# Kernel optimization log

Measured on AMD Instinct MI355X. Metric: run time of the kernel, lower is better.

Reference implementation:

```python
"""Hybrid decoder trunk: 4 interleaved layers (MLA, RWKV-7, MLA, RWKV-7), each a single SiLU-gated mixer sub-layer with a 4-head memory cross-attention head group.

Inputs:  x (BATCH, SEQ, D_MODEL) float32, mem (BATCH, 256, D_MODEL) float32,
         positions (BATCH, SEQ) int32 plus per-layer parameters.
Output:  (BATCH, SEQ, D_MODEL) float32, after the final RMSNorm.
"""
import jax
import jax.numpy as jnp
from jax import lax

D_MODEL = 1024
BATCH = 4
SEQ = 8192
DEPTH = 4

N_MEM = 256
X_HEADS = 4
X_HEAD_DIM = 128
X_WIDTH = X_HEADS * X_HEAD_DIM
MLA_HEADS = 12
QK_NOPE = 128
QK_ROPE = 64
V_HEAD = 128
Q_LORA = 384
KV_LORA = 256
ROPE_THETA = 10000.0
MIX_WIDTH = MLA_HEADS * V_HEAD
INNER = MIX_WIDTH + X_WIDTH
RWKV_HEAD = 64
RWKV_HEADS = MIX_WIDTH // RWKV_HEAD
DECAY_LORA = 64
ICLR_LORA = 64
GN_EPS = 64e-5
NORM_EPS = 1e-6
Q_BLOCK = 128
N_MIXERS = 2
N_MLA = (DEPTH + 1) // 2
N_RWKV = DEPTH // 2
MLA_IN = Q_LORA + KV_LORA + QK_ROPE + X_WIDTH + INNER
RWKV_SHIFT = 3 * MIX_WIDTH + DECAY_LORA + ICLR_LORA
RWKV_IN = RWKV_SHIFT + X_WIDTH + INNER


def split_cols(u, sizes):
    out, start = [], 0
    for n in sizes:
        out.append(u[..., start:start + n])
        start += n
    return out


def rmsnorm(x, g):
    xf = x.astype(jnp.float32)
    y = xf * lax.rsqrt(jnp.mean(xf * xf, axis=-1, keepdims=True) + NORM_EPS)
    return (y * g.astype(jnp.float32)).astype(x.dtype)


def rope_tables(positions):
    inv_freq = ROPE_THETA ** (-jnp.arange(0, QK_ROPE, 2, dtype=jnp.float32) / QK_ROPE)
    ang = positions.astype(jnp.float32)[..., None] * inv_freq
    return jnp.cos(ang), jnp.sin(ang)


def apply_rope(x, cos, sin):
    cos = cos.astype(x.dtype)
    sin = sin.astype(x.dtype)
    x1, x2 = x[..., 0::2], x[..., 1::2]
    return jnp.stack([x1 * cos - x2 * sin, x1 * sin + x2 * cos], axis=-1).reshape(x.shape)


def causal_block_attention(q_nope, q_rope, k_nope, k_rope, v):
    B, S, H, _ = q_nope.shape
    n_blocks = S // Q_BLOCK
    scale = (QK_NOPE + QK_ROPE) ** -0.5
    key_idx = jnp.arange(S)

    def to_blocks(t):
        return jnp.moveaxis(t.reshape(B, n_blocks, Q_BLOCK, *t.shape[2:]), 1, 0)

    def one_block(args):
        qn, qr, blk = args
        s = (jnp.einsum('bqhd,bkhd->bhqk', qn, k_nope)
             + jnp.einsum('bqhr,bkr->bhqk', qr, k_rope)).astype(jnp.float32) * scale
        q_idx = blk * Q_BLOCK + jnp.arange(Q_BLOCK)
        s = jnp.where(key_idx[None, :] <= q_idx[:, None], s, -jnp.inf)
        p = jax.nn.softmax(s, axis=-1).astype(v.dtype)
        return jnp.einsum('bhqk,bkhd->bqhd', p, v)

    out = lax.map(one_block, (to_blocks(q_nope), to_blocks(q_rope), jnp.arange(n_blocks)))
    return jnp.moveaxis(out, 0, 1).reshape(B, S, H * V_HEAD)


def mla_mixer(c_q, c_kv, k_rope_raw, cos, sin, q_norm_g, kv_norm_g, w_uq, w_ukv):
    B, S, _ = c_q.shape
    q = (rmsnorm(c_q, q_norm_g) @ w_uq).reshape(B, S, MLA_HEADS, QK_NOPE + QK_ROPE)
    q_nope = q[..., :QK_NOPE]
    q_rope = apply_rope(q[..., QK_NOPE:], cos[:, :, None, :], sin[:, :, None, :])
    kv = (rmsnorm(c_kv, kv_norm_g) @ w_ukv).reshape(B, S, MLA_HEADS, QK_NOPE + V_HEAD)
    k_nope, v = kv[..., :QK_NOPE], kv[..., QK_NOPE:]
    k_rope = apply_rope(k_rope_raw, cos, sin)
    return causal_block_attention(q_nope, q_rope, k_nope, k_rope, v)


def rwkv7_scan(r, w, k, v, kk, a):
    B, S, H, N = r.shape

    def step(state, inp):
        r_t, w_t, k_t, v_t, kk_t, a_t = inp
        sa = jnp.einsum('bhvk,bhk->bhv', state, -kk_t)
        state = (state * w_t[:, :, None, :]
                 + sa[..., None] * (kk_t * a_t)[:, :, None, :]
                 + v_t[..., None] * k_t[:, :, None, :])
        return state, jnp.einsum('bhvk,bhk->bhv', state, r_t)

    xs = tuple(jnp.moveaxis(t, 1, 0) for t in (r, w, k, v, kk, a))
    _, y = lax.scan(step, jnp.zeros((B, H, N, N), jnp.float32), xs)
    return jnp.moveaxis(y, 0, 1)


def rwkv7_mixer(u_shift, mu, w0, w2, a0, a2, k_k, k_a, r_k, gn_w, gn_b):
    B, S, _ = u_shift.shape
    f32 = jnp.float32
    u = u_shift.astype(f32)
    u_prev = jnp.pad(u[:, :-1], ((0, 0), (1, 0), (0, 0)))
    u = u + (u_prev - u) * mu.astype(f32)
    r, k, v, wd, ad = split_cols(u, (MIX_WIDTH, MIX_WIDTH, MIX_WIDTH, DECAY_LORA, ICLR_LORA))
    w = -jax.nn.softplus(-(w0.astype(f32) + jnp.tanh(wd) @ w2.astype(f32))) - 0.5
    decay = jnp.exp(-jnp.exp(w))
    a = jax.nn.sigmoid(a0.astype(f32) + ad @ a2.astype(f32))

    def heads(t):
        return t.reshape(B, S, RWKV_HEADS, RWKV_HEAD)

    kk = heads(k * k_k.astype(f32))
    kk = kk / jnp.maximum(jnp.linalg.norm(kk, axis=-1, keepdims=True), 1e-12)
    k = k * (1.0 + (a - 1.0) * k_a.astype(f32))
    r, decay, k, v, a = heads(r), heads(decay), heads(k), heads(v), heads(a)
    y = rwkv7_scan(r, decay, k, v, kk, a)
    mean = jnp.mean(y, axis=-1, keepdims=True)
    var = jnp.mean(jnp.square(y - mean), axis=-1, keepdims=True)
    y = (y - mean) * lax.rsqrt(var + GN_EPS)
    y = y * gn_w.astype(f32).reshape(RWKV_HEADS, RWKV_HEAD) + gn_b.astype(f32).reshape(RWKV_HEADS, RWKV_HEAD)
    bonus = jnp.sum(r * k * r_k.astype(f32).reshape(RWKV_HEADS, RWKV_HEAD), axis=-1, keepdims=True) * v
    return (y + bonus).reshape(B, S, MIX_WIDTH).astype(u_shift.dtype)


def memory_attention(q, mem_k, mem_v):
    B, S = q.shape[:2]
    s = jnp.einsum('bshd,bmhd->bhsm', q, mem_k).astype(jnp.float32) * X_HEAD_DIM ** -0.5
    p = jax.nn.softmax(s, axis=-1).astype(mem_v.dtype)
    return jnp.einsum('bhsm,bmhd->bshd', p, mem_v).reshape(B, S, X_WIDTH)


def setup_inputs(seed: int = 0) -> dict:
    key = jax.random.key(seed)
    ks = iter(jax.random.split(key, 32))

    def nrm(shape, scale):
        return scale * jax.random.normal(next(ks), shape, jnp.float32)

    def gain(shape):
        return 1.0 + nrm(shape, 0.02)

    def unif(shape, lo, hi):
        return jax.random.uniform(next(ks), shape, jnp.float32, lo, hi)

    x = nrm((BATCH, SEQ, D_MODEL), 1.0)
    mem = nrm((BATCH, N_MEM, D_MODEL), 1.0)
    offset = jax.random.randint(next(ks), (BATCH, 1), 0, 4096, dtype=jnp.int32)
    positions = (offset + jnp.arange(SEQ, dtype=jnp.int32)[None, :]).astype(jnp.int32)
    return {
        'x': x,
        'mem': mem,
        'positions': positions,
        'norm_g': gain((DEPTH, D_MODEL)),
        'mem_norm_g': gain((DEPTH, D_MODEL)),
        'w_mem_kv': nrm((DEPTH, D_MODEL, 2 * X_WIDTH), D_MODEL ** -0.5),
        'w_in_mla': nrm((N_MLA, D_MODEL, MLA_IN), D_MODEL ** -0.5),
        'mla_q_norm_g': gain((N_MLA, Q_LORA)),
        'mla_kv_norm_g': gain((N_MLA, KV_LORA)),
        'mla_w_uq': nrm((N_MLA, Q_LORA, MLA_HEADS * (QK_NOPE + QK_ROPE)), Q_LORA ** -0.5),
        'mla_w_ukv': nrm((N_MLA, KV_LORA, MLA_HEADS * (QK_NOPE + V_HEAD)), KV_LORA ** -0.5),
        'w_in_rwkv': nrm((N_RWKV, D_MODEL, RWKV_IN), D_MODEL ** -0.5),
        'rwkv_mu': unif((N_RWKV, RWKV_SHIFT), 0.0, 1.0),
        'rwkv_w0': unif((N_RWKV, MIX_WIDTH), -6.0, -1.0),
        'rwkv_w2': nrm((N_RWKV, DECAY_LORA, MIX_WIDTH), 0.1 * DECAY_LORA ** -0.5),
        'rwkv_a0': nrm((N_RWKV, MIX_WIDTH), 0.1),
        'rwkv_a2': nrm((N_RWKV, ICLR_LORA, MIX_WIDTH), 0.1 * ICLR_LORA ** -0.5),
        'rwkv_k_k': 0.85 + nrm((N_RWKV, MIX_WIDTH), 0.02),
        'rwkv_k_a': gain((N_RWKV, MIX_WIDTH)),
        'rwkv_r_k': nrm((N_RWKV, MIX_WIDTH), 0.1),
        'rwkv_gn_w': gain((N_RWKV, MIX_WIDTH)),
        'rwkv_gn_b': nrm((N_RWKV, MIX_WIDTH), 0.02),
        'w_out': nrm((DEPTH, INNER, D_MODEL), INNER ** -0.5),
        'final_g': gain((D_MODEL,)),
    }


def reference(x, mem, positions, norm_g, mem_norm_g, w_mem_kv, w_in_mla, mla_q_norm_g,
              mla_kv_norm_g, mla_w_uq, mla_w_ukv, w_in_rwkv, rwkv_mu, rwkv_w0, rwkv_w2,
              rwkv_a0, rwkv_a2, rwkv_k_k, rwkv_k_a, rwkv_r_k, rwkv_gn_w, rwkv_gn_b,
              w_out, final_g):
    B, S, _ = x.shape
    M = mem.shape[1]
    cos, sin = rope_tables(positions)
    for i in range(DEPTH):
        h = rmsnorm(x, norm_g[i])
        m = rmsnorm(mem, mem_norm_g[i])
        mem_k, mem_v = split_cols(m @ w_mem_kv[i], (X_WIDTH, X_WIDTH))
        mem_k = mem_k.reshape(B, M, X_HEADS, X_HEAD_DIM)
        mem_v = mem_v.reshape(B, M, X_HEADS, X_HEAD_DIM)
        j = i // N_MIXERS
        if i % N_MIXERS == 0:
            u = h @ w_in_mla[j]
            c_q, c_kv, k_rope_raw, q_mem, gate = split_cols(
                u, (Q_LORA, KV_LORA, QK_ROPE, X_WIDTH, INNER))
            mix = mla_mixer(c_q, c_kv, k_rope_raw, cos, sin, mla_q_norm_g[j],
                            mla_kv_norm_g[j], mla_w_uq[j], mla_w_ukv[j])
        else:
            u = h @ w_in_rwkv[j]
            u_shift, q_mem, gate = split_cols(u, (RWKV_SHIFT, X_WIDTH, INNER))
            mix = rwkv7_mixer(u_shift, rwkv_mu[j], rwkv_w0[j], rwkv_w2[j], rwkv_a0[j],
                              rwkv_a2[j], rwkv_k_k[j], rwkv_k_a[j], rwkv_r_k[j],
                              rwkv_gn_w[j], rwkv_gn_b[j])
        mem_out = memory_attention(q_mem.reshape(B, S, X_HEADS, X_HEAD_DIM), mem_k, mem_v)
        y = jnp.concatenate([mix, mem_out], axis=-1) * jax.nn.silu(gate)
        x = x + y @ w_out[i]
    return rmsnorm(x, final_g)
```

## Files before the change

### kernel.hip

```cpp
#include <hip/hip_runtime.h>
#include <hip/hip_cooperative_groups.h>
#include <cstdio>
#include <cstring>
namespace cg = cooperative_groups;

#define PROBE_MASK 0
#define EXTRA_SYNCS 0
#define HYP1 0
#define HYP2 0
#define HYP3 0
#define HYP4 0
#define HYP5 0
#ifndef MULTI_LAUNCH
#define MULTI_LAUNCH 0
#endif

#define DI __device__ __forceinline__
typedef unsigned short u16;
typedef __attribute__((ext_vector_type(8))) short bf16x8;
typedef __attribute__((ext_vector_type(16))) float f32x16;
typedef __attribute__((ext_vector_type(2))) __bf16 bf2_t;
typedef __attribute__((ext_vector_type(2))) float f2_t;
typedef __attribute__((ext_vector_type(4))) unsigned u32x4;
typedef __attribute__((ext_vector_type(2))) unsigned u32x2;
// ... 144 lines not shown
}

DI void phase_norm(const Params& p, int L, int c) {
  const int tid = otid(), w = tid >> 6, lane = tid & 63;
  const bool rw = L & 1;
  const float* xs = (L == 0) ? p.x : p.out;
  u16* H = (u16*)(p.ws + OFF_H);
  for (int lr = blockIdx.x * 4 + w; lr < TC; lr += gridDim.x * 4) {
    int gt = gtok(rw, c, lr);
    rms_row_bf16(xs + (size_t)gt * 1024, p.norm_g + L * 1024, H + (size_t)lr * 1024, lane);
  }
}

DI void phase_final_norm(const Params& p, bool dry) {
  const int tid = otid(), w = tid >> 6, lane = tid & 63;
  for (int row = blockIdx.x * 4 + w; row < 32768; row += gridDim.x * 4) {
    float* xr = p.out + (size_t)row * 1024;
    float4 v[4]; float ss = 0.f;
#pragma unroll
    for (int i = 0; i < 4; ++i) { v[i] = *(const float4*)(xr + i * 256 + lane * 4); ss += v[i].x * v[i].x + v[i].y * v[i].y + v[i].z * v[i].z + v[i].w * v[i].w; }
    ss = wave_sum(ss);
    float rs = rsqrtf(ss * (1.f / 1024.f) + 1e-6f);
#pragma unroll
    for (int i = 0; i < 4; ++i) {
      float4 gg = *(const float4*)(p.final_g + i * 256 + lane * 4);
      float4 o; o.x = v[i].x * rs * gg.x; o.y = v[i].y * rs * gg.y; o.z = v[i].z * rs * gg.z; o.w = v[i].w * rs * gg.w;
      if (!dry) *(float4*)(xr + i * 256 + lane * 4) = o;
    }
  }
}

template <int TJ, bool SWAP, class Epi>
DI void gemm_phase(const u16* __restrict__ A, size_t strideAz, int lda, const u16* __restrict__ Bt, size_t strideBz, int ldb,
                   int Z, int Mt, int Nt, int GM, int K, char* smem, const Epi& epi) {
  constexpr int BN = 64 * TJ;
  constexpr int NB = BN / 32;
  const int tid = otid(), w = tid >> 6, lane = tid & 63, r = lane & 31, h = lane >> 5;
  const int wm = w >> 1, wn = w & 1;
  u16* As = (u16*)smem;
  u16* Bs = As + 2 * 256 * 72;
  const int G = gridDim.x, per = Mt * Nt, total = Z * per;
  const int lrow = tid >> 3, lcc = (tid & 7) * 8;
  const int nk = K >> 6;
  for (int base = 0; base < total; base += G) {
    const int t = blockIdx.x;
    const int q = base + (((G & 7) == 0) ? ((t & 7) * (G >> 3) + (t >> 3)) : t);
    if (q >= total) continue;
    const int z = q / per, qq = q - z * per;
    const int grp = qq / (GM * Nt), within = qq - grp * GM * Nt;
    const int mt = grp * GM + (within % GM), nt = within / GM;
    const int mta = (HYP1 && epi.dry) ? 0 : mt, nta = (HYP1 && epi.dry) ? 0 : nt;
    const u16* Ag = A + z * strideAz + (size_t)(mta * 256 + lrow) * lda + lcc;
    const u16* Bg = Bt + z * strideBz + (size_t)(nta * BN + lrow) * ldb + lcc;
    u32x4 ra[8], rb[NB];
    f32x16 acc[4][TJ];
#pragma unroll
    for (int i = 0; i < 4; ++i)
#pragma unroll
      for (int j = 0; j < TJ; ++j)
#pragma unroll
        for (int e = 0; e < 16; ++e) acc[i][j][e] = 0.f;
    __syncthreads();
#pragma unroll
    for (int i = 0; i < 8; ++i) ra[i] = *(const u32x4*)(Ag + (size_t)(32 * i) * lda);
#pragma unroll
    for (int i = 0; i < NB; ++i) rb[i] = *(const u32x4*)(Bg + (size_t)(32 * i) * ldb);
#pragma unroll
    for (int i = 0; i < 8; ++i) *(u32x4*)(As + (lrow + 32 * i) * 72 + lcc) = ra[i];
#pragma unroll
    for (int i = 0; i < NB; ++i) *(u32x4*)(Bs + (lrow + 32 * i) * 72 + lcc) = rb[i];
#pragma unroll
    for (int i = 0; i < 8; ++i) ra[i] = *(const u32x4*)(Ag + (size_t)(32 * i) * lda + 64);
#pragma unroll
    for (int i = 0; i < NB; ++i) rb[i] = *(const u32x4*)(Bg + (size_t)(32 * i) * ldb + 64);
    __syncthreads();
    for (int kt2 = 0; kt2 < nk; kt2 += 2) {
#pragma unroll
      for (int u = 0; u < 2; ++u) {
        const int kt = kt2 + u;
        const u16* as = As + u * 256 * 72 + (128 * wm + r) * 72 + 8 * h;
        const u16* bs = Bs + u * BN * 72 + (32 * TJ * wn + r) * 72 + 8 * h;
        bf16x8 af[2][4], bfr[2][TJ];
#pragma unroll
        for (int i = 0; i < 4; ++i) af[0][i] = *(const bf16x8*)(as + (32 * i) * 72);
#pragma unroll
        for (int j = 0; j < TJ; ++j) bfr[0][j] = *(const bf16x8*)(bs + (32 * j) * 72);
#pragma unroll
        for (int ks = 0; ks < 4; ++ks) {
          if (ks < 3) {
#pragma unroll
            for (int i = 0; i < 4; ++i) af[(ks + 1) & 1][i] = *(const bf16x8*)(as + (32 * i) * 72 + 16 * (ks + 1));
#pragma unroll
            for (int j = 0; j < TJ; ++j) bfr[(ks + 1) & 1][j] = *(const bf16x8*)(bs + (32 * j) * 72 + 16 * (ks + 1));
          }
          __builtin_amdgcn_sched_barrier(0);
#pragma unroll
          for (int i = 0; i < 4; ++i)
#pragma unroll
            for (int j = 0; j < TJ; ++j)
              acc[i][j] = SWAP ? MFMA32(bfr[ks & 1][j], af[ks & 1][i], acc[i][j]) : MFMA32(af[ks & 1][i], bfr[ks & 1][j], acc[i][j]);
          if (ks == 0 && !(HYP2 && epi.dry)) {
            if (kt + 1 < nk) {
              u16* ad = As + (u ^ 1) * 256 * 72; u16* bd = Bs + (u ^ 1) * BN * 72;
#pragma unroll
              for (int i = 0; i < 8; ++i) *(u32x4*)(ad + (lrow + 32 * i) * 72 + lcc) = ra[i];
#pragma unroll
              for (int i = 0; i < NB; ++i) *(u32x4*)(bd + (lrow + 32 * i) * 72 + lcc) = rb[i];
            }
            if (kt + 2 < nk) {
#pragma unroll
              for (int i = 0; i < 8; ++i) ra[i] = *(const u32x4*)(Ag + (size_t)(32 * i) * lda + (kt + 2) * 64);
#pragma unroll
              for (int i = 0; i < NB; ++i) rb[i] = *(const u32x4*)(Bg + (size_t)(32 * i) * ldb + (kt + 2) * 64);
            }
          }
          __builtin_amdgcn_sched_barrier(0);
        }
        __syncthreads();
      }
    }
#pragma unroll
    for (int i = 0; i < 4; ++i)
#pragma unroll
      for (int j = 0; j < TJ; ++j) {
        if (SWAP) epi(z, mt * 256 + 128 * wm + 32 * i + r, nt * BN + 32 * TJ * wn + 32 * j, h, acc[i][j]);
        else epi(z, mt * 256 + 128 * wm + 32 * i, nt * BN + 32 * TJ * wn + 32 * j + r, h, acc[i][j]);
      }
  }
}

struct EpiStoreBf16 {
  u16* C; int ldc; int ncols; bool dry;
  DI void operator()(int z, int row, int colbase, int h, const f32x16& a) const {
    if (dry) return;
#pragma unroll
    for (int g = 0; g < 4; ++g) {
      const int col = colbase + 8 * g + 4 * h;
      if (col < ncols) {
        u32x2 pk = {pack2(a[4 * g], a[4 * g + 1]), pack2(a[4 * g + 2], a[4 * g + 3])};
        *(u32x2*)(C + (size_t)row * ldc + col) = pk;
      }
    }
  }
};
struct EpiResid {
  const float* xin; float* xout; bool rw; int c; bool dry;
  DI void operator()(int z, int row, int colbase, int h, const f32x16& a) const {
// ... 315 lines not shown
      if (otid() == 0) *s_item = atomicAdd(cnt + x, 1);
      __syncthreads();
      const int item = *s_item;
      if (item >= 192) break;
      const int qt = 63 - (item & 63), bh = 3 * x + (item >> 6);
      const int lb = bh / 12, head = bh - lb * 12;
      const int q0 = qt * 128;
      attn_item<192>(Q + ((size_t)(lb * 12 + head) * 8192 + q0) * 192, 192, Kb + (size_t)(lb * 12 + head) * 8192 * 192,
                     Vt + (size_t)(lb * 12 + head) * 128 * 8192, 8192, 2 * (qt + 1), q0, true,
                     0.07216878364870323f * 1.4426950408889634f,
                     U + (size_t)(lb * 8192 + q0) * LDU_M + M_GATE + head * 128, LDU_M, smem, dry);
    }
  }
  for (;;) {
    __syncthreads();
    if (otid() == 0) *s_item = atomicAdd(cnt + 8, 1);
    __syncthreads();
    const int item = *s_item;
    if (item >= 512) break;
    memattn_item(p, L, c, item, smem, dry);
  }
}

DI void scan_item(const Params& p, int L, int c, int item, char* smem, bool dry) {
  const int tid = otid(), w = tid >> 6, lane = tid & 63, r = lane & 31, h = lane >> 5;
  const int j = L >> 1;
  const int b = item / 48, rem = item - b * 48, head = rem >> 1, half = rem & 1;
  float* PA  = (float*)smem;
  float* LO  = PA;
  float* Vst = PA + 32 * 5 * 64;
  float* Yst = Vst + 32 * 32;
  float* PRM = Yst + 32 * 32;
  float* BON = PRM + 10 * 64;
  float* CC  = BON + 32;
  u16* A1  = (u16*)(CC + 80);
  u16* W2t = A1 + 2 * 32 * 72;
  const u16* U = (const u16*)(p.ws + OFF_U);
  const u16* BND = (const u16*)(p.ws + OFF_BND);
  u16* YR = (u16*)(p.ws + OFF_YR); u16* BV = (u16*)(p.ws + OFF_BV);
  float* ST = (float*)(p.ws + OFF_ST); float* BS = (float*)(p.ws + OFF_BS);
  float* STATE = (float*)(p.ws + OFF_STATE);
  __syncthreads();
  if (tid < 64) {
    const float* mu = p.mu + j * SHIFTW;
    const int hc = head * 64 + tid;
    PRM[0 * 64 + tid] = mu[R_R + hc]; PRM[1 * 64 + tid] = mu[R_K + hc]; PRM[2 * 64 + tid] = mu[R_WD + tid]; PRM[3 * 64 + tid] = mu[R_AD + tid];
    PRM[4 * 64 + tid] = p.w0[j * 1536 + hc]; PRM[5 * 64 + tid] = p.a0[j * 1536 + hc]; PRM[6 * 64 + tid] = p.k_k[j * 1536 + hc];
    PRM[7 * 64 + tid] = p.k_a[j * 1536 + hc]; PRM[8 * 64 + tid] = p.r_k[j * 1536 + hc];
    PRM[9 * 64 + tid] = (tid < 32) ? mu[R_V + head * 64 + 32 * half + tid] : 0.f;
  }
  for (int e = tid; e < 8192; e += 256) {
    int arr = e >> 12, jj = (e >> 6) & 63, cc = e & 63;
    const float* src = (arr ? p.a2 : p.w2) + (size_t)j * 64 * 1536;
    W2t[(arr * 64 + cc) * 72 + jj] = f2bf(src[jj * 1536 + head * 64 + cc]);
  }
  const int rowl = lane >> 3, ks = lane & 7, row32 = 8 * w + rowl;
  float S[8];
  {
    float* sp = STATE + ((size_t)((b * 24 + head) * 64 + 32 * half + row32)) * 64 + 8 * ks;
#pragma unroll
    for (int i = 0; i < 8; ++i) S[i] = (c == 0) ? 0.f : sp[i];
  }
  const int tt = tid >> 3, cs = tid & 7;
  uint4 Rr_c, Rr_p, Rk_c, Rk_p, Rw_c, Rw_p, Ra_c, Ra_p, Rv_c, Rv_p;
  const uint4 zero4 = {0u, 0u, 0u, 0u};
  auto load_raw = [&](int tc) {
    const int lr = b * 4096 + tc * 32 + tt;
    const int s = c * 4096 + tc * 32 + tt;
// ... 51 lines not shown
        acc = MFMA32(a, bw, acc);
      }
#pragma unroll
      for (int e = 0; e < 16; ++e) LO[(arr * 32 + crow(e, h)) * 64 + 32 * nt + r] = acc[e];
    }
    __syncthreads();
    float lw[8], la[8];
    {
      float4 t0 = *(const float4*)(LO + (0 * 32 + tt) * 64 + cs * 8), t1 = *(const float4*)(LO + (0 * 32 + tt) * 64 + cs * 8 + 4);
      lw[0] = t0.x; lw[1] = t0.y; lw[2] = t0.z; lw[3] = t0.w; lw[4] = t1.x; lw[5] = t1.y; lw[6] = t1.z; lw[7] = t1.w;
      t0 = *(const float4*)(LO + (1 * 32 + tt) * 64 + cs * 8); t1 = *(const float4*)(LO + (1 * 32 + tt) * 64 + cs * 8 + 4);
      la[0] = t0.x; la[1] = t0.y; la[2] = t0.z; la[3] = t0.w; la[4] = t1.x; la[5] = t1.y; la[6] = t1.z; la[7] = t1.w;
    }
    __syncthreads();
    {
      float dec[8], kk[8], av[8], kp[8];
      float ssq = 0.f, bon = 0.f;
#pragma unroll
      for (int e = 0; e < 8; ++e) {
        const int ch = cs * 8 + e;
        float xx = -(lw[e] + PRM[4 * 64 + ch]);
        float sp = fmaxf(xx, 0.f) + __logf(1.f + fexp(-fabsf(xx)));
        float wv = -sp - 0.5f;
        dec[e] = fexp(-fexp(wv));
        float a = frcp(1.f + fexp(-(la[e] + PRM[5 * 64 + ch])));
        av[e] = a;
        kk[e] = km[e] * PRM[6 * 64 + ch];
        ssq += kk[e] * kk[e];
        kp[e] = km[e] * (1.f + (a - 1.f) * PRM[7 * 64 + ch]);
        bon += rm[e] * kp[e] * PRM[8 * 64 + ch];
      }
      ssq = red8(ssq); bon = red8(bon);
      const float inv = 1.f / fmaxf(sqrtf(ssq), 1e-12f);
      float nk[8], bb[8], dr[8];
      float c1 = 0.f, c2 = 0.f;
#pragma unroll
      for (int e = 0; e < 8; ++e) {
        float kn = kk[e] * inv; nk[e] = -kn; bb[e] = kn * av[e];
        c1 = fmaf(bb[e], rm[e], c1); c2 = fmaf(kp[e], rm[e], c2); dr[e] = dec[e] * rm[e];
      }
      c1 = red8(c1); c2 = red8(c2);
      float* pa = PA + tt * 320 + cs * 8;
      *(float4*)(pa) = make_float4(dec[0], dec[1], dec[2], dec[3]); *(float4*)(pa + 4) = make_float4(dec[4], dec[5], dec[6], dec[7]);
      *(float4*)(pa + 64) = make_float4(nk[0], nk[1], nk[2], nk[3]); *(float4*)(pa + 68) = make_float4(nk[4], nk[5], nk[6], nk[7]);
      *(float4*)(pa + 128) = make_float4(bb[0], bb[1], bb[2], bb[3]); *(float4*)(pa + 132) = make_float4(bb[4], bb[5], bb[6], bb[7]);
      *(float4*)(pa + 192) = make_float4(kp[0], kp[1], kp[2], kp[3]); *(float4*)(pa + 196) = make_float4(kp[4], kp[5], kp[6], kp[7]);
      *(float4*)(pa + 256) = make_float4(dr[0], dr[1], dr[2], dr[3]); *(float4*)(pa + 260) = make_float4(dr[4], dr[5], dr[6], dr[7]);
      if (cs == 0) { BON[tt] = bon; CC[tt * 2] = c1; CC[tt * 2 + 1] = c2; }
    }
    __syncthreads();
    if (tc + 1 < 128) load_raw(tc + 1);
    {
      typedef float f2v __attribute__((ext_vector_type(2)));
      typedef float f4v __attribute__((ext_vector_type(4)));
      const float* pa0 = PA + ks * 8;
      const float* vs0 = Vst + row32;
      f4v d0 = *(const f4v*)(pa0), d1 = *(const f4v*)(pa0 + 4);
      f4v n0 = *(const f4v*)(pa0 + 64), n1 = *(const f4v*)(pa0 + 68);
      f4v b0 = *(const f4v*)(pa0 + 128), b1 = *(const f4v*)(pa0 + 132);
      f4v k0 = *(const f4v*)(pa0 + 192), k1 = *(const f4v*)(pa0 + 196);
      f4v r0 = *(const f4v*)(pa0 + 256), r1 = *(const f4v*)(pa0 + 260);
      f2v cc = *(const f2v*)(CC);
      float vv = vs0[0];
      f2v S01 = {S[0], S[1]}, S23 = {S[2], S[3]}, S45 = {S[4], S[5]}, S67 = {S[6], S[7]};
#pragma unroll 2
      for (int t = 0; t < ((HYP4 && dry) ? 0 : 32); ++t) {
        const float* pa = pa0 + (t + 1) * 320;
        const f4v xd0 = *(const f4v*)(pa), xd1 = *(const f4v*)(pa + 4);
        const f4v xn0 = *(const f4v*)(pa + 64), xn1 = *(const f4v*)(pa + 68);
        const f4v xb0 = *(const f4v*)(pa + 128), xb1 = *(const f4v*)(pa + 132);
        const f4v xk0 = *(const f4v*)(pa + 192), xk1 = *(const f4v*)(pa + 196);
        const f4v xr0 = *(const f4v*)(pa + 256), xr1 = *(const f4v*)(pa + 260);
        const f2v xcc = *(const f2v*)(CC + (t + 1) * 2);
        const float xvv = vs0[(t + 1) * 32];
        __builtin_amdgcn_sched_barrier(0);
        f2v sa2 = S01 * n0.xy; f2v y2 = S01 * r0.xy;
        sa2 = __builtin_elementwise_fma(S23, n0.zw, sa2); y2 = __builtin_elementwise_fma(S23, r0.zw, y2);
        sa2 = __builtin_elementwise_fma(S45, n1.xy, sa2); y2 = __builtin_elementwise_fma(S45, r1.xy, y2);
        sa2 = __builtin_elementwise_fma(S67, n1.zw, sa2); y2 = __builtin_elementwise_fma(S67, r1.zw, y2);
        float sa = sa2.x + sa2.y, yp = y2.x + y2.y;
        sa += dppf(sa, 0); yp += dppf(yp, 0);
        sa += dppf(sa, 1); yp += dppf(yp, 1);
        sa += dppf(sa, 2); yp += dppf(yp, 2);
        const f2v sav = {sa, sa}, vv2 = {vv, vv};
        S01 = __builtin_elementwise_fma(sav, b0.xy, __builtin_elementwise_fma(S01, d0.xy, vv2 * k0.xy));
        S23 = __builtin_elementwise_fma(sav, b0.zw, __builtin_elementwise_fma(S23, d0.zw, vv2 * k0.zw));
        S45 = __builtin_elementwise_fma(sav, b1.xy, __builtin_elementwise_fma(S45, d1.xy, vv2 * k1.xy));
        S67 = __builtin_elementwise_fma(sav, b1.zw, __builtin_elementwise_fma(S67, d1.zw, vv2 * k1.zw));
        const float y = fmaf(vv, cc.y, fmaf(sa, cc.x, yp));
        if (ks == 0) Yst[t * 32 + row32] = y;
        __builtin_amdgcn_sched_barrier(0);
        d0 = xd0; d1 = xd1; n0 = xn0; n1 = xn1; b0 = xb0; b1 = xb1; k0 = xk0; k1 = xk1; r0 = xr0; r1 = xr1; vv = xvv; cc = xcc;
      }
      S[0] = S01.x; S[1] = S01.y; S[2] = S23.x; S[3] = S23.y; S[4] = S45.x; S[5] = S45.y; S[6] = S67.x; S[7] = S67.y;
    }
    __syncthreads();
    {
      const int c4 = cs & 3;
      float y8[8], v8[8];
      float4 t0 = *(const float4*)(Yst + tt * 32 + c4 * 8), t1 = *(const float4*)(Yst + tt * 32 + c4 * 8 + 4);
      y8[0] = t0.x; y8[1] = t0.y; y8[2] = t0.z; y8[3] = t0.w; y8[4] = t1.x; y8[5] = t1.y; y8[6] = t1.z; y8[7] = t1.w;
      float sm = 0.f, sq = 0.f;
#pragma unroll
      for (int e = 0; e < 8; ++e) { sm += y8[e]; sq += y8[e] * y8[e]; }
      sm = red4(sm); sq = red4(sq);
      const float bon = BON[tt];
      t0 = *(const float4*)(Vst + tt * 32 + c4 * 8); t1 = *(const float4*)(Vst + tt * 32 + c4 * 8 + 4);
      v8[0] = t0.x * bon; v8[1] = t0.y * bon; v8[2] = t0.z * bon; v8[3] = t0.w * bon; v8[4] = t1.x * bon; v8[5] = t1.y * bon; v8[6] = t1.z * bon; v8[7] = t1.w * bon;
      if (cs < 4 && !dry) {
        const size_t o = (size_t)lr * 1536 + head * 64 + 32 * half + cs * 8;
        *(uint4*)(YR + o) = pack8(y8);
        *(uint4*)(BV + o) = pack8(v8);
        if (cs == 0) {
          float* stp = ST + ((size_t)(lr * 24 + head) * 2 + half) * 2;
          stp[0] = sm; stp[1] = sq;
        }
      }
    }
  }
  if (c == 0 && !dry) {
    float* sp = STATE + ((size_t)((b * 24 + head) * 64 + 32 * half + row32)) * 64 + 8 * ks;
#pragma unroll
    for (int i = 0; i < 8; ++i) sp[i] = S[i];
  }
}

DI void phase_scan(const Params& p, int L, int c, char* smem, int* s_item, bool dry) {
// ... 27 lines not shown
    u16* gp = U + (size_t)lr * LDU_R + R_GATE + ch0;
    unpack8(*(const uint4*)gp, g);
    const float* gw = p.gn_w + j * 1536 + ch0; const float* gb = p.gn_b + j * 1536 + ch0;
#pragma unroll
    for (int e = 0; e < 8; ++e) o[e] = ((y[e] - mean) * rstd * gw[e] + gb[e] + bv[e]) * silu(g[e]);
    if (!dry) *(uint4*)gp = pack8(o);
  }
  if (c == 0) {
    u16* BND = (u16*)(p.ws + OFF_BND);
    for (int idx = blockIdx.x * 256 + otid(); idx < 4 * (SHIFTW / 8); idx += G * 256) {
      const int b = idx / (SHIFTW / 8), cc = idx - b * (SHIFTW / 8);
      *(uint4*)(BND + (size_t)b * SHIFTW + cc * 8) = *(const uint4*)(U + (size_t)(b * 4096 + 4095) * LDU_R + cc * 8);
    }
  }
}

enum { PH_PREP = 0, PH_NORM, PH_GEMM_IN, PH_KVPREP, PH_GEMM_UP, PH_ATTN, PH_SCAN, PH_FINALIZE, PH_GEMM_OUT, PH_FINAL };
constexpr int NSTEPS = 46;

DI void decode_step(int step, int& ph, int& L, int& c) {
  if (step == 0) { ph = PH_PREP; L = 0; c = 0; return; }
  if (step == NSTEPS - 1) { ph = PH_FINAL; L = 0; c = 0; return; }
  int s = step - 1;
  int pr = s / 22, rem = s - pr * 22;
  if (rem < 12) {
    L = 2 * pr; c = rem / 6; int k = rem - c * 6;
    ph = (k == 0) ? PH_NORM : (k == 1) ? PH_GEMM_IN : (k == 2) ? PH_KVPREP : (k == 3) ? PH_GEMM_UP : (k == 4) ? PH_ATTN : PH_GEMM_OUT;
  } else {
    rem -= 12; L = 2 * pr + 1; c = rem / 5; int k = rem - c * 5;
    ph = (k == 0) ? PH_NORM : (k == 1) ? PH_GEMM_IN : (k == 2) ? PH_SCAN : (k == 3) ? PH_FINALIZE : PH_GEMM_OUT;
  }
}

DI void run_step(const Params& p, int ph, int L, int c, char* smem, int* s_item, bool dry_in) {
  const bool dry = dry_in && !(HYP5 && (ph == PH_GEMM_IN || ph == PH_GEMM_UP));
  char* ws = p.ws;
  const bool rw = L & 1;
  const int j = L >> 1;
  switch (ph) {
    case PH_PREP: phase_prep(p, smem); break;
    case PH_NORM:
      phase_norm(p, L, c);
      if (L == 0 && c == 0) {
        EpiMemKV epi{(u16*)(ws + OFF_MEMK), (u16*)(ws + OFF_MEMVT), false};
        gemm_phase<2, false>((const u16*)(ws + OFF_MEMH), 1024ull * 1024, 1024, (const u16*)(ws + OFF_WT_MEMKV), 1024ull * 1024, 1024, 4, 4, 8, 4, 1024, smem, epi);
      }
      break;
    case PH_GEMM_IN:
      if (!rw) {
        EpiStoreBf16 epi{(u16*)(ws + OFF_U), LDU_M, LDU_M, dry};
        gemm_phase<2, true>((const u16*)(ws + OFF_H), 0, 1024, (const u16*)(ws + OFF_WT_INMLA) + (size_t)j * 3328 * 1024, 0, 1024, 1, 64, 26, 8, 1024, smem, epi);
      } else {
        EpiStoreBf16 epi{(u16*)(ws + OFF_U), LDU_R, LDU_R, dry};
        gemm_phase<2, true>((const u16*)(ws + OFF_H), 0, 1024, (const u16*)(ws + OFF_WT_INRW) + (size_t)j * 7296 * 1024, 0, 1024, 1, 64, 57, 8, 1024, smem, epi);
      }
      break;
    case PH_KVPREP: phase_kvprep(p, L, c, dry); break;
    case PH_GEMM_UP: {
      EpiUQ e1{(u16*)(ws + OFF_Q), (const float*)(ws + OFF_COS), (const float*)(ws + OFF_SIN), c, dry};
      gemm_phase<2, true>((const u16*)(ws + OFF_U) + M_CQ, 0, LDU_M, (const u16*)(ws + OFF_WT_UQ) + (size_t)j * 2304 * 384, 0, 384, 1, 64, 18, 8, 384, smem, e1);
      EpiUK e2{(u16*)(ws + OFF_K), dry};
      gemm_phase<2, true>((const u16*)(ws + OFF_U) + M_CKV, 0, LDU_M, (const u16*)(ws + OFF_WT_UKV) + (size_t)j * 3072 * 256, 0, 256, 1, 64, 12, 8, 256, smem, e2);
      EpiUV e3{(u16*)(ws + OFF_VT), dry};
      gemm_phase<2, false>((const u16*)(ws + OFF_U) + M_CKV, 0, LDU_M, (const u16*)(ws + OFF_WT_UKV) + (size_t)j * 3072 * 256 + 1536ull * 256, 0, 256, 1, 64, 12, 8, 256, smem, e3);
    } break;
    case PH_ATTN: phase_attn(p, L, c, smem, s_item, dry); break;
    case PH_SCAN: phase_scan(p, L, c, smem, s_item, dry); break;
    case PH_FINALIZE: phase_finalize(p, L, c, dry); break;
    case PH_GEMM_OUT: {
      EpiResid epi{(L == 0) ? p.x : (const float*)p.out, p.out, rw, c, dry};
      gemm_phase<2, true>((const u16*)(ws + OFF_U) + (rw ? R_GATE : M_GATE), 0, rw ? LDU_R : LDU_M, (const u16*)(ws + OFF_WT_OUT) + (size_t)L * 1024 * 2048, 0, 2048,
                 1, 64, 8, 8, 2048, smem, epi);
    } break;
    case PH_FINAL: phase_final_norm(p, dry); break;
  }
}

DI void grid_barrier(unsigned* bar, unsigned& epoch) {
  __syncthreads();
  ++epoch;
  if (threadIdx.x == 0) {
    __builtin_amdgcn_fence(__ATOMIC_RELEASE, "agent");
    asm volatile("s_waitcnt vmcnt(0)" ::: "memory");
    const unsigned target = epoch * gridDim.x;
    __hip_atomic_fetch_add(bar, 1u, __ATOMIC_RELAXED, __HIP_MEMORY_SCOPE_AGENT);
    unsigned spins = 0;
    while (__hip_atomic_load(bar, __ATOMIC_RELAXED, __HIP_MEMORY_SCOPE_AGENT) < target) {
      __builtin_amdgcn_s_sleep(2);
      if (++spins > (1u << 22)) break;
    }
    __builtin_amdgcn_fence(__ATOMIC_ACQUIRE, "agent");
    asm volatile("s_waitcnt vmcnt(0)" ::: "memory");
  }
  __syncthreads();
}

__global__ void __launch_bounds__(256, 1) hybrid_megakernel(Params p, int s_lo, int s_hi, int coop, int probe_mask) {
  __shared__ __attribute__((aligned(16))) char smem[SMEM_BYTES];
  __shared__ int s_item;
  unsigned* bar = (unsigned*)(p.ws + OFF_BAR);
  unsigned epoch = 0;
  if (coop == 2) cg::this_grid().sync();
  for (int st = s_lo; st < s_hi; ++st) {
    int ph, L, c;
    decode_step(st, ph, L, c);
    for (int rep = ((probe_mask >> ph) & 1) ? 0 : 1; rep < 2; ++rep) {
      run_step(p, ph, L, c, smem, &s_item, rep == 0);
      if (coop && (rep == 0 || st + 1 < s_hi)) grid_barrier(bar, epoch);
      if (coop) for (int xs = 0; xs < EXTRA_SYNCS; ++xs) grid_barrier(bar, epoch);
    }
  }
}

extern "C" void kernel_launch(void* const* d_in, const int* in_sizes, int n_in, void* d_out, int out_size, void* d_ws, size_t ws_size,
                              hipStream_t stream) {
  if (ws_size < WS_NEED) { fprintf(stderr, "workspace too small: %zu < %zu\n", ws_size, (size_t)WS_NEED); return; }
  Params p;
  memset(&p, 0, sizeof(p));
  p.x = (const float*)d_in[0]; p.mem = (const float*)d_in[1]; p.pos = (const int*)d_in[2];
  p.norm_g = (const float*)d_in[3]; p.mem_norm_g = (const float*)d_in[4]; p.w_mem_kv = (const float*)d_in[5];
  p.w_in_mla = (const float*)d_in[6]; p.q_norm_g = (const float*)d_in[7]; p.kv_norm_g = (const float*)d_in[8];
  p.w_uq = (const float*)d_in[9]; p.w_ukv = (const float*)d_in[10]; p.w_in_rwkv = (const float*)d_in[11];
  p.mu = (const float*)d_in[12]; p.w0 = (const float*)d_in[13]; p.w2 = (const float*)d_in[14]; p.a0 = (const float*)d_in[15];
  p.a2 = (const float*)d_in[16]; p.k_k = (const float*)d_in[17]; p.k_a = (const float*)d_in[18]; p.r_k = (const float*)d_in[19];
  p.gn_w = (const float*)d_in[20]; p.gn_b = (const float*)d_in[21]; p.w_out = (const float*)d_in[22]; p.final_g = (const float*)d_in[23];
  p.out = (float*)d_out; p.ws = (char*)d_ws;
  static int grid_blocks = 0;
  if (!grid_blocks) {
    int dev = 0, cus = 0, per_cu = 0;
    hipGetDevice(&dev);
    hipDeviceGetAttribute(&cus, hipDeviceAttributeMultiprocessorCount, dev);
    hipOccupancyMaxActiveBlocksPerMultiprocessor(&per_cu, hybrid_megakernel, 256, 0);
    if (per_cu > 2) per_cu = 2;
    if (per_cu < 1) per_cu = 1;
    grid_blocks = cus * per_cu;
  }
#if MULTI_LAUNCH
  for (int s = 0; s < NSTEPS; ++s) hipLaunchKernelGGL(hybrid_megakernel, dim3(grid_blocks), dim3(256), 0, stream, p, s, s + 1, 0, 0);
#else
  int s_lo = 0, s_hi = NSTEPS, coop = 1, probe_mask = PROBE_MASK;
  void* args[] = {&p, &s_lo, &s_hi, &coop, &probe_mask};
  hipMemsetAsync((char*)d_ws + OFF_BAR, 0, 256, stream);
// ... 5 lines not shown
```

Measured before the change: 13.62 ms.

## Map GEMM tiles by XCC id, interleave loads with MFMA, simplify RWKV scan

Each block reads its hardware XCC id, takes a per-XCC rank through an atomic counter, and after the first step uses (xcc, rank) as its virtual tile index, so that GEMM tile groups (GM now 4) stay on one XCC for L2 reuse. The GEMM inner loop precomputes global and LDS offsets, splits the LDS stores and the next global loads across two k-substeps, and adds sched_group_barrier hints to interleave them with MFMAs. The RWKV scan drops the precomputed correction constants and the packed float2 math. It goes back to scalar state updates with a separate y reduction after the state update, which adds ALU and reduction work per step. Probe hooks (HYP flags) are removed.

```diff
diff --git a/kernel.hip b/kernel.hip
--- a/kernel.hip
+++ b/kernel.hip
@@ -200,7 +200,7 @@
 
 template <int TJ, bool SWAP, class Epi>
 DI void gemm_phase(const u16* __restrict__ A, size_t strideAz, int lda, const u16* __restrict__ Bt, size_t strideBz, int ldb,
-                   int Z, int Mt, int Nt, int GM, int K, char* smem, const Epi& epi) {
+                   int Z, int Mt, int Nt, int GM, int K, char* smem, const Epi& epi, int vt) {
   constexpr int BN = 64 * TJ;
   constexpr int NB = BN / 32;
   const int tid = otid(), w = tid >> 6, lane = tid & 63, r = lane & 31, h = lane >> 5;
@@ -210,16 +210,20 @@
   const int G = gridDim.x, per = Mt * Nt, total = Z * per;
   const int lrow = tid >> 3, lcc = (tid & 7) * 8;
   const int nk = K >> 6;
+  unsigned aoff[8], boff[NB];
+#pragma unroll
+  for (int i = 0; i < 8; ++i) aoff[i] = (unsigned)((lrow + 32 * i) * lda + lcc);
+#pragma unroll
+  for (int i = 0; i < NB; ++i) boff[i] = (unsigned)((lrow + 32 * i) * ldb + lcc);
+  const int lds_st = lrow * 72 + lcc;
   for (int base = 0; base < total; base += G) {
-    const int t = blockIdx.x;
-    const int q = base + (((G & 7) == 0) ? ((t & 7) * (G >> 3) + (t >> 3)) : t);
+    const int q = base + vt;
     if (q >= total) continue;
     const int z = q / per, qq = q - z * per;
     const int grp = qq / (GM * Nt), within = qq - grp * GM * Nt;
     const int mt = grp * GM + (within % GM), nt = within / GM;
-    const int mta = (HYP1 && epi.dry) ? 0 : mt, nta = (HYP1 && epi.dry) ? 0 : nt;
-    const u16* Ag = A + z * strideAz + (size_t)(mta * 256 + lrow) * lda + lcc;
-    const u16* Bg = Bt + z * strideBz + (size_t)(nta * BN + lrow) * ldb + lcc;
+    const u16* Ag = A + z * strideAz + (size_t)(mt * 256) * lda;
+    const u16* Bg = Bt + z * strideBz + (size_t)(nt * BN) * ldb;
     u32x4 ra[8], rb[NB];
     f32x16 acc[4][TJ];
 #pragma unroll
@@ -230,17 +234,17 @@
         for (int e = 0; e < 16; ++e) acc[i][j][e] = 0.f;
     __syncthreads();
 #pragma unroll
-    for (int i = 0; i < 8; ++i) ra[i] = *(const u32x4*)(Ag + (size_t)(32 * i) * lda);
-#pragma unroll
-    for (int i = 0; i < NB; ++i) rb[i] = *(const u32x4*)(Bg + (size_t)(32 * i) * ldb);
-#pragma unroll
-    for (int i = 0; i < 8; ++i) *(u32x4*)(As + (lrow + 32 * i) * 72 + lcc) = ra[i];
-#pragma unroll
-    for (int i = 0; i < NB; ++i) *(u32x4*)(Bs + (lrow + 32 * i) * 72 + lcc) = rb[i];
-#pragma unroll
-    for (int i = 0; i < 8; ++i) ra[i] = *(const u32x4*)(Ag + (size_t)(32 * i) * lda + 64);
-#pragma unroll
-    for (int i = 0; i < NB; ++i) rb[i] = *(const u32x4*)(Bg + (size_t)(32 * i) * ldb + 64);
+    for (int i = 0; i < 8; ++i) ra[i] = *(const u32x4*)(Ag + aoff[i]);
+#pragma unroll
+    for (int i = 0; i < NB; ++i) rb[i] = *(const u32x4*)(Bg + boff[i]);
+#pragma unroll
+    for (int i = 0; i < 8; ++i) *(u32x4*)(As + lds_st + (32 * i) * 72) = ra[i];
+#pragma unroll
+    for (int i = 0; i < NB; ++i) *(u32x4*)(Bs + lds_st + (32 * i) * 72) = rb[i];
+#pragma unroll
+    for (int i = 0; i < 8; ++i) ra[i] = *(const u32x4*)(Ag + 64 + aoff[i]);
+#pragma unroll
+    for (int i = 0; i < NB; ++i) rb[i] = *(const u32x4*)(Bg + 64 + boff[i]);
     __syncthreads();
     for (int kt2 = 0; kt2 < nk; kt2 += 2) {
 #pragma unroll
@@ -267,20 +271,23 @@
 #pragma unroll
             for (int j = 0; j < TJ; ++j)
               acc[i][j] = SWAP ? MFMA32(bfr[ks & 1][j], af[ks & 1][i], acc[i][j]) : MFMA32(af[ks & 1][i], bfr[ks & 1][j], acc[i][j]);
-          if (ks == 0 && !(HYP2 && epi.dry)) {
-            if (kt + 1 < nk) {
-              u16* ad = As + (u ^ 1) * 256 * 72; u16* bd = Bs + (u ^ 1) * BN * 72;
-#pragma unroll
-              for (int i = 0; i < 8; ++i) *(u32x4*)(ad + (lrow + 32 * i) * 72 + lcc) = ra[i];
-#pragma unroll
-              for (int i = 0; i < NB; ++i) *(u32x4*)(bd + (lrow + 32 * i) * 72 + lcc) = rb[i];
-            }
-            if (kt + 2 < nk) {
-#pragma unroll
-              for (int i = 0; i < 8; ++i) ra[i] = *(const u32x4*)(Ag + (size_t)(32 * i) * lda + (kt + 2) * 64);
-#pragma unroll
-              for (int i = 0; i < NB; ++i) rb[i] = *(const u32x4*)(Bg + (size_t)(32 * i) * ldb + (kt + 2) * 64);
-            }
+          if (ks == 0 && kt + 1 < nk) {
+            u16* ad = As + (u ^ 1) * 256 * 72 + lds_st; u16* bd = Bs + (u ^ 1) * BN * 72 + lds_st;
+#pragma unroll
+            for (int i = 0; i < 8; ++i) *(u32x4*)(ad + (32 * i) * 72) = ra[i];
+#pragma unroll
+            for (int i = 0; i < NB; ++i) *(u32x4*)(bd + (32 * i) * 72) = rb[i];
+#pragma unroll
+            for (int i = 0; i < 6; ++i) { __builtin_amdgcn_sched_group_barrier(0x008, 1, 0); __builtin_amdgcn_sched_group_barrier(0x200, 2, 0); }
+          }
+          if (ks == 1 && kt + 2 < nk) {
+            const u16* ag = Ag + (kt + 2) * 64; const u16* bg = Bg + (kt + 2) * 64;
+#pragma unroll
+            for (int i = 0; i < 8; ++i) ra[i] = *(const u32x4*)(ag + aoff[i]);
+#pragma unroll
+            for (int i = 0; i < NB; ++i) rb[i] = *(const u32x4*)(bg + boff[i]);
+#pragma unroll
+            for (int i = 0; i < 6; ++i) { __builtin_amdgcn_sched_group_barrier(0x008, 1, 0); __builtin_amdgcn_sched_group_barrier(0x020, 2, 0); }
           }
           __builtin_amdgcn_sched_barrier(0);
         }
@@ -662,8 +669,7 @@
   float* Yst = Vst + 32 * 32;
   float* PRM = Yst + 32 * 32;
   float* BON = PRM + 10 * 64;
-  float* CC  = BON + 32;
-  u16* A1  = (u16*)(CC + 80);
+  u16* A1  = (u16*)(BON + 32);
   u16* W2t = A1 + 2 * 32 * 72;
   const u16* U = (const u16*)(p.ws + OFF_U);
   const u16* BND = (const u16*)(p.ws + OFF_BND);
@@ -781,67 +787,56 @@
       }
       ssq = red8(ssq); bon = red8(bon);
       const float inv = 1.f / fmaxf(sqrtf(ssq), 1e-12f);
-      float nk[8], bb[8], dr[8];
-      float c1 = 0.f, c2 = 0.f;
-#pragma unroll
-      for (int e = 0; e < 8; ++e) {
-        float kn = kk[e] * inv; nk[e] = -kn; bb[e] = kn * av[e];
-        c1 = fmaf(bb[e], rm[e], c1); c2 = fmaf(kp[e], rm[e], c2); dr[e] = dec[e] * rm[e];
-      }
-      c1 = red8(c1); c2 = red8(c2);
+      float nk[8], bb[8];
+#pragma unroll
+      for (int e = 0; e < 8; ++e) { float kn = kk[e] * inv; nk[e] = -kn; bb[e] = kn * av[e]; }
       float* pa = PA + tt * 320 + cs * 8;
       *(float4*)(pa) = make_float4(dec[0], dec[1], dec[2], dec[3]); *(float4*)(pa + 4) = make_float4(dec[4], dec[5], dec[6], dec[7]);
       *(float4*)(pa + 64) = make_float4(nk[0], nk[1], nk[2], nk[3]); *(float4*)(pa + 68) = make_float4(nk[4], nk[5], nk[6], nk[7]);
       *(float4*)(pa + 128) = make_float4(bb[0], bb[1], bb[2], bb[3]); *(float4*)(pa + 132) = make_float4(bb[4], bb[5], bb[6], bb[7]);
       *(float4*)(pa + 192) = make_float4(kp[0], kp[1], kp[2], kp[3]); *(float4*)(pa + 196) = make_float4(kp[4], kp[5], kp[6], kp[7]);
-      *(float4*)(pa + 256) = make_float4(dr[0], dr[1], dr[2], dr[3]); *(float4*)(pa + 260) = make_float4(dr[4], dr[5], dr[6], dr[7]);
-      if (cs == 0) { BON[tt] = bon; CC[tt * 2] = c1; CC[tt * 2 + 1] = c2; }
+      *(float4*)(pa + 256) = make_float4(rm[0], rm[1], rm[2], rm[3]); *(float4*)(pa + 260) = make_float4(rm[4], rm[5], rm[6], rm[7]);
+      if (cs == 0) BON[tt] = bon;
     }
     __syncthreads();
     if (tc + 1 < 128) load_raw(tc + 1);
     {
-      typedef float f2v __attribute__((ext_vector_type(2)));
-      typedef float f4v __attribute__((ext_vector_type(4)));
       const float* pa0 = PA + ks * 8;
       const float* vs0 = Vst + row32;
-      f4v d0 = *(const f4v*)(pa0), d1 = *(const f4v*)(pa0 + 4);
-      f4v n0 = *(const f4v*)(pa0 + 64), n1 = *(const f4v*)(pa0 + 68);
-      f4v b0 = *(const f4v*)(pa0 + 128), b1 = *(const f4v*)(pa0 + 132);
-      f4v k0 = *(const f4v*)(pa0 + 192), k1 = *(const f4v*)(pa0 + 196);
-      f4v r0 = *(const f4v*)(pa0 + 256), r1 = *(const f4v*)(pa0 + 260);
-      f2v cc = *(const f2v*)(CC);
+      float4 d0 = *(const float4*)(pa0), d1 = *(const float4*)(pa0 + 4);
+      float4 n0 = *(const float4*)(pa0 + 64), n1 = *(const float4*)(pa0 + 68);
+      float4 b0 = *(const float4*)(pa0 + 128), b1 = *(const float4*)(pa0 + 132);
+      float4 k0 = *(const float4*)(pa0 + 192), k1 = *(const float4*)(pa0 + 196);
+      float4 r0 = *(const float4*)(pa0 + 256), r1 = *(const float4*)(pa0 + 260);
       float vv = vs0[0];
-      f2v S01 = {S[0], S[1]}, S23 = {S[2], S[3]}, S45 = {S[4], S[5]}, S67 = {S[6], S[7]};
 #pragma unroll 2
-      for (int t = 0; t < ((HYP4 && dry) ? 0 : 32); ++t) {
+      for (int t = 0; t < 32; ++t) {
         const float* pa = pa0 + (t + 1) * 320;
-        const f4v xd0 = *(const f4v*)(pa), xd1 = *(const f4v*)(pa + 4);
-        const f4v xn0 = *(const f4v*)(pa + 64), xn1 = *(const f4v*)(pa + 68);
-        const f4v xb0 = *(const f4v*)(pa + 128), xb1 = *(const f4v*)(pa + 132);
-        const f4v xk0 = *(const f4v*)(pa + 192), xk1 = *(const f4v*)(pa + 196);
-        const f4v xr0 = *(const f4v*)(pa + 256), xr1 = *(const f4v*)(pa + 260);
-        const f2v xcc = *(const f2v*)(CC + (t + 1) * 2);
+        const float4 xd0 = *(const float4*)(pa), xd1 = *(const float4*)(pa + 4);
+        const float4 xn0 = *(const float4*)(pa + 64), xn1 = *(const float4*)(pa + 68);
+        const float4 xb0 = *(const float4*)(pa + 128), xb1 = *(const float4*)(pa + 132);
+        const float4 xk0 = *(const float4*)(pa + 192), xk1 = *(const float4*)(pa + 196);
+        const float4 xr0 = *(const float4*)(pa + 256), xr1 = *(const float4*)(pa + 260);
         const float xvv = vs0[(t + 1) * 32];
         __builtin_amdgcn_sched_barrier(0);
-        f2v sa2 = S01 * n0.xy; f2v y2 = S01 * r0.xy;
-        sa2 = __builtin_elementwise_fma(S23, n0.zw, sa2); y2 = __builtin_elementwise_fma(S23, r0.zw, y2);
-        sa2 = __builtin_elementwise_fma(S45, n1.xy, sa2); y2 = __builtin_elementwise_fma(S45, r1.xy, y2);
-        sa2 = __builtin_elementwise_fma(S67, n1.zw, sa2); y2 = __builtin_elementwise_fma(S67, r1.zw, y2);
-        float sa = sa2.x + sa2.y, yp = y2.x + y2.y;
-        sa += dppf(sa, 0); yp += dppf(yp, 0);
-        sa += dppf(sa, 1); yp += dppf(yp, 1);
-        sa += dppf(sa, 2); yp += dppf(yp, 2);
-        const f2v sav = {sa, sa}, vv2 = {vv, vv};
-        S01 = __builtin_elementwise_fma(sav, b0.xy, __builtin_elementwise_fma(S01, d0.xy, vv2 * k0.xy));
-        S23 = __builtin_elementwise_fma(sav, b0.zw, __builtin_elementwise_fma(S23, d0.zw, vv2 * k0.zw));
-        S45 = __builtin_elementwise_fma(sav, b1.xy, __builtin_elementwise_fma(S45, d1.xy, vv2 * k1.xy));
-        S67 = __builtin_elementwise_fma(sav, b1.zw, __builtin_elementwise_fma(S67, d1.zw, vv2 * k1.zw));
-        const float y = fmaf(vv, cc.y, fmaf(sa, cc.x, yp));
+        float sa0 = S[0] * n0.x, sa1 = S[1] * n0.y;
+        sa0 = fmaf(S[2], n0.z, sa0); sa1 = fmaf(S[3], n0.w, sa1);
+        sa0 = fmaf(S[4], n1.x, sa0); sa1 = fmaf(S[5], n1.y, sa1);
+        sa0 = fmaf(S[6], n1.z, sa0); sa1 = fmaf(S[7], n1.w, sa1);
+        float sa = red8(sa0 + sa1);
+        S[0] = fmaf(sa, b0.x, fmaf(S[0], d0.x, vv * k0.x)); S[1] = fmaf(sa, b0.y, fmaf(S[1], d0.y, vv * k0.y));
+        S[2] = fmaf(sa, b0.z, fmaf(S[2], d0.z, vv * k0.z)); S[3] = fmaf(sa, b0.w, fmaf(S[3], d0.w, vv * k0.w));
+        S[4] = fmaf(sa, b1.x, fmaf(S[4], d1.x, vv * k1.x)); S[5] = fmaf(sa, b1.y, fmaf(S[5], d1.y, vv * k1.y));
+        S[6] = fmaf(sa, b1.z, fmaf(S[6], d1.z, vv * k1.z)); S[7] = fmaf(sa, b1.w, fmaf(S[7], d1.w, vv * k1.w));
+        float y0 = S[0] * r0.x, y1 = S[1] * r0.y;
+        y0 = fmaf(S[2], r0.z, y0); y1 = fmaf(S[3], r0.w, y1);
+        y0 = fmaf(S[4], r1.x, y0); y1 = fmaf(S[5], r1.y, y1);
+        y0 = fmaf(S[6], r1.z, y0); y1 = fmaf(S[7], r1.w, y1);
+        float y = red8(y0 + y1);
         if (ks == 0) Yst[t * 32 + row32] = y;
         __builtin_amdgcn_sched_barrier(0);
-        d0 = xd0; d1 = xd1; n0 = xn0; n1 = xn1; b0 = xb0; b1 = xb1; k0 = xk0; k1 = xk1; r0 = xr0; r1 = xr1; vv = xvv; cc = xcc;
-      }
-      S[0] = S01.x; S[1] = S01.y; S[2] = S23.x; S[3] = S23.y; S[4] = S45.x; S[5] = S45.y; S[6] = S67.x; S[7] = S67.y;
+        d0 = xd0; d1 = xd1; n0 = xn0; n1 = xn1; b0 = xb0; b1 = xb1; k0 = xk0; k1 = xk1; r0 = xr0; r1 = xr1; vv = xvv;
+      }
     }
     __syncthreads();
     {
@@ -935,7 +930,7 @@
   }
 }
 
-DI void run_step(const Params& p, int ph, int L, int c, char* smem, int* s_item, bool dry_in) {
+DI void run_step(const Params& p, int ph, int L, int c, char* smem, int* s_item, bool dry_in, int vt) {
   const bool dry = dry_in && !(HYP5 && (ph == PH_GEMM_IN || ph == PH_GEMM_UP));
   char* ws = p.ws;
   const bool rw = L & 1;
@@ -946,26 +941,26 @@
       phase_norm(p, L, c);
       if (L == 0 && c == 0) {
         EpiMemKV epi{(u16*)(ws + OFF_MEMK), (u16*)(ws + OFF_MEMVT), false};
-        gemm_phase<2, false>((const u16*)(ws + OFF_MEMH), 1024ull * 1024, 1024, (const u16*)(ws + OFF_WT_MEMKV), 1024ull * 1024, 1024, 4, 4, 8, 4, 1024, smem, epi);
+        gemm_phase<2, false>((const u16*)(ws + OFF_MEMH), 1024ull * 1024, 1024, (const u16*)(ws + OFF_WT_MEMKV), 1024ull * 1024, 1024, 4, 4, 8, 4, 1024, smem, epi, vt);
       }
       break;
     case PH_GEMM_IN:
       if (!rw) {
         EpiStoreBf16 epi{(u16*)(ws + OFF_U), LDU_M, LDU_M, dry};
-        gemm_phase<2, true>((const u16*)(ws + OFF_H), 0, 1024, (const u16*)(ws + OFF_WT_INMLA) + (size_t)j * 3328 * 1024, 0, 1024, 1, 64, 26, 8, 1024, smem, epi);
+        gemm_phase<2, true>((const u16*)(ws + OFF_H), 0, 1024, (const u16*)(ws + OFF_WT_INMLA) + (size_t)j * 3328 * 1024, 0, 1024, 1, 64, 26, 4, 1024, smem, epi, vt);
       } else {
         EpiStoreBf16 epi{(u16*)(ws + OFF_U), LDU_R, LDU_R, dry};
-        gemm_phase<2, true>((const u16*)(ws + OFF_H), 0, 1024, (const u16*)(ws + OFF_WT_INRW) + (size_t)j * 7296 * 1024, 0, 1024, 1, 64, 57, 8, 1024, smem, epi);
+        gemm_phase<2, true>((const u16*)(ws + OFF_H), 0, 1024, (const u16*)(ws + OFF_WT_INRW) + (size_t)j * 7296 * 1024, 0, 1024, 1, 64, 57, 4, 1024, smem, epi, vt);
       }
       break;
     case PH_KVPREP: phase_kvprep(p, L, c, dry); break;
     case PH_GEMM_UP: {
       EpiUQ e1{(u16*)(ws + OFF_Q), (const float*)(ws + OFF_COS), (const float*)(ws + OFF_SIN), c, dry};
-      gemm_phase<2, true>((const u16*)(ws + OFF_U) + M_CQ, 0, LDU_M, (const u16*)(ws + OFF_WT_UQ) + (size_t)j * 2304 * 384, 0, 384, 1, 64, 18, 8, 384, smem, e1);
+      gemm_phase<2, true>((const u16*)(ws + OFF_U) + M_CQ, 0, LDU_M, (const u16*)(ws + OFF_WT_UQ) + (size_t)j * 2304 * 384, 0, 384, 1, 64, 18, 4, 384, smem, e1, vt);
       EpiUK e2{(u16*)(ws + OFF_K), dry};
-      gemm_phase<2, true>((const u16*)(ws + OFF_U) + M_CKV, 0, LDU_M, (const u16*)(ws + OFF_WT_UKV) + (size_t)j * 3072 * 256, 0, 256, 1, 64, 12, 8, 256, smem, e2);
+      gemm_phase<2, true>((const u16*)(ws + OFF_U) + M_CKV, 0, LDU_M, (const u16*)(ws + OFF_WT_UKV) + (size_t)j * 3072 * 256, 0, 256, 1, 64, 12, 4, 256, smem, e2, vt);
       EpiUV e3{(u16*)(ws + OFF_VT), dry};
-      gemm_phase<2, false>((const u16*)(ws + OFF_U) + M_CKV, 0, LDU_M, (const u16*)(ws + OFF_WT_UKV) + (size_t)j * 3072 * 256 + 1536ull * 256, 0, 256, 1, 64, 12, 8, 256, smem, e3);
+      gemm_phase<2, false>((const u16*)(ws + OFF_U) + M_CKV, 0, LDU_M, (const u16*)(ws + OFF_WT_UKV) + (size_t)j * 3072 * 256 + 1536ull * 256, 0, 256, 1, 64, 12, 4, 256, smem, e3, vt);
     } break;
     case PH_ATTN: phase_attn(p, L, c, smem, s_item, dry); break;
     case PH_SCAN: phase_scan(p, L, c, smem, s_item, dry); break;
@@ -973,7 +968,7 @@
     case PH_GEMM_OUT: {
       EpiResid epi{(L == 0) ? p.x : (const float*)p.out, p.out, rw, c, dry};
       gemm_phase<2, true>((const u16*)(ws + OFF_U) + (rw ? R_GATE : M_GATE), 0, rw ? LDU_R : LDU_M, (const u16*)(ws + OFF_WT_OUT) + (size_t)L * 1024 * 2048, 0, 2048,
-                 1, 64, 8, 8, 2048, smem, epi);
+                 1, 64, 8, 4, 2048, smem, epi, vt);
     } break;
     case PH_FINAL: phase_final_norm(p, dry); break;
   }
@@ -1004,13 +999,34 @@
   unsigned* bar = (unsigned*)(p.ws + OFF_BAR);
   unsigned epoch = 0;
   if (coop == 2) cg::this_grid().sync();
+  __shared__ int s_vt;
+  int myx = 0, myrank = 0;
+  if (coop && threadIdx.x == 0) {
+    myx = (int)(__builtin_amdgcn_s_getreg((3 << 11) | 20) & 7u);
+    myrank = (int)__hip_atomic_fetch_add(bar + 16 + myx, 1u, __ATOMIC_RELAXED, __HIP_MEMORY_SCOPE_AGENT);
+  }
+  int vt = blockIdx.x;
+  {
+    const int G = gridDim.x, t = blockIdx.x;
+    vt = ((G & 7) == 0) ? ((t & 7) * (G >> 3) + (t >> 3)) : t;
+  }
   for (int st = s_lo; st < s_hi; ++st) {
     int ph, L, c;
     decode_step(st, ph, L, c);
     for (int rep = ((probe_mask >> ph) & 1) ? 0 : 1; rep < 2; ++rep) {
-      run_step(p, ph, L, c, smem, &s_item, rep == 0);
+      run_step(p, ph, L, c, smem, &s_item, rep == 0, vt);
       if (coop && (rep == 0 || st + 1 < s_hi)) grid_barrier(bar, epoch);
       if (coop) for (int xs = 0; xs < EXTRA_SYNCS; ++xs) grid_barrier(bar, epoch);
+    }
+    if (coop && st == s_lo) {
+      if (threadIdx.x == 0) {
+        const int G = gridDim.x;
+        bool ok = (G & 7) == 0;
+        for (int x = 0; x < 8; ++x) ok = ok && ((int)__hip_atomic_load(bar + 16 + x, __ATOMIC_RELAXED, __HIP_MEMORY_SCOPE_AGENT) == (G >> 3));
+        s_vt = ok ? (myx * (G >> 3) + myrank) : vt;
+      }
+      __syncthreads();
+      vt = s_vt;
     }
   }
 }
```

After: 13.34 ms. -2.0%, faster.
